# Kernel tuning notes

Measured on AMD Instinct MI355X. Metric: run time of the kernel, lower is better.

The kernel has to match this reference:

```python
import math
import jax, jax.numpy as jnp
from jax import lax
import numpy as np

D_MODEL = 1024
BATCH = 2
SEQ = 8192
DEPTH = 4

GRID_W = 64
CTX_LEN = 256
HEAD_DIM = 64
BLOCK = 128
EPS = 1e-6
ROPE_BASE = 10000.0
DIFF_HEADS = 4
DIFF_V = 2 * HEAD_DIM
SWA_Q_HEADS = 8
SWA_KV_HEADS = 2
SWA_GROUP = SWA_Q_HEADS // SWA_KV_HEADS
WINDOW = 128
MLA_HEADS = 8
MLA_Q_LORA = 512
MLA_KV_LORA = 256
MLA_NOPE = 64
MLA_ROPE = 32
MLA_QK = MLA_NOPE + MLA_ROPE
MLA_V = 64
NA_HEADS = 8
NA_ROWS_MAX = 8
NA_COLS = 16
D_FF = 4 * D_MODEL
N_EVEN = (DEPTH + 1) // 2
N_ODD = DEPTH // 2
EVEN_SPLITS = (DIFF_HEADS * 2 * HEAD_DIM, DIFF_HEADS * 2 * HEAD_DIM, DIFF_HEADS * DIFF_V,
               SWA_Q_HEADS * HEAD_DIM, SWA_KV_HEADS * HEAD_DIM, SWA_KV_HEADS * HEAD_DIM)
ODD_SPLITS = (MLA_Q_LORA, MLA_KV_LORA, MLA_ROPE,
              NA_HEADS * HEAD_DIM, NA_HEADS * HEAD_DIM, NA_HEADS * HEAD_DIM)
EVEN_IN = sum(EVEN_SPLITS)
ODD_IN = sum(ODD_SPLITS)
MIX_OUT = DIFF_HEADS * DIFF_V + SWA_Q_HEADS * HEAD_DIM


def rmsnorm(x, g):
    xf = x.astype(jnp.float32)
    y = xf * lax.rsqrt(jnp.mean(xf * xf, axis=-1, keepdims=True) + EPS)
    return (y * g.astype(jnp.float32)).astype(x.dtype)


def modulate(x, g, shift, scale):
    return rmsnorm(x, g) * (1.0 + scale) + shift


def split_cols(p, sizes):
    idx = [int(i) for i in np.cumsum(sizes)[:-1]]
    return jnp.split(p, idx, axis=-1)


def axial_rope_tables(n_tokens, rot_dim):
    t = jnp.arange(n_tokens, dtype=jnp.int32)
    row = (t // GRID_W).astype(jnp.float32)
    col = (t % GRID_W).astype(jnp.float32)
    n_freq = rot_dim // 4
    freqs = jnp.power(ROPE_BASE, -jnp.arange(n_freq, dtype=jnp.float32) / n_freq)
    ar = row[:, None] * freqs[None, :]
    ac = col[:, None] * freqs[None, :]
    ang = jnp.concatenate([ar, ar, ac, ac], axis=-1)
    return jnp.cos(ang), jnp.sin(ang)


def rope_2d(x, cos, sin):
    shape = (1, x.shape[1]) + (1,) * (x.ndim - 3) + (x.shape[-1],)
    x1, x2, x3, x4 = jnp.split(x, 4, axis=-1)
    rot = jnp.concatenate([-x2, x1, -x4, x3], axis=-1)
    return (x * cos.reshape(shape) + rot * sin.reshape(shape)).astype(x.dtype)


def sweep_query_blocks(fn, *qs):
    B, S = qs[0].shape[:2]
    nb = S // BLOCK
    blocks = tuple(jnp.moveaxis(q.reshape((B, nb, BLOCK) + q.shape[2:]), 1, 0) for q in qs)
    out = lax.map(lambda a: fn(*a), blocks)
    return jnp.moveaxis(out, 0, 1).reshape((B, S) + out.shape[3:])


def mha_attend(q, k, v, bias=None, mask=None):
    s = jnp.einsum('bqhd,bkhd->bhqk', q, k).astype(jnp.float32) * (q.shape[-1] ** -0.5)
    if bias is not None:
        s = s + bias[None]
    if mask is not None:
        s = jnp.where(mask, s, -jnp.inf)
    p = jax.nn.softmax(s, axis=-1)
    return jnp.einsum('bhqk,bkhd->bqhd', p.astype(v.dtype), v)


def diff_attend(q, k, v, lam):
    s = jnp.einsum('bqhtd,bkhtd->bthqk', q, k).astype(jnp.float32) * (q.shape[-1] ** -0.5)
    a = jax.nn.softmax(s, axis=-1)
    p = a[:, 0] - lam * a[:, 1]
    return jnp.einsum('bhqk,bkhe->bqhe', p.astype(v.dtype), v)


def gqa_sink_attend(q, k, v, sink, mask=None):
    s = jnp.einsum('bqhgd,bkhd->bhgqk', q, k).astype(jnp.float32) * (q.shape[-1] ** -0.5)
    if mask is not None:
        s = jnp.where(mask, s, -jnp.inf)
    sk = sink.astype(jnp.float32)[None, :, :, None, None]
    m = jnp.maximum(jnp.max(s, axis=-1, keepdims=True), sk)
    e = jnp.exp(s - m)
    p = e / (jnp.sum(e, axis=-1, keepdims=True) + jnp.exp(sk - m))
    return jnp.einsum('bhgqk,bkhd->bqhgd', p.astype(v.dtype), v)


def window_gqa(q, k, v, kc, vc, sink):
    B, S = q.shape[:2]
    nb = S // BLOCK
    L = kc.shape[1]

    def band(t):
        tp = jnp.pad(t, ((0, 0), (BLOCK, BLOCK), (0, 0), (0, 0))).reshape((B, nb + 2, BLOCK) + t.shape[2:])
        strip = jnp.concatenate([tp[:, :-2], tp[:, 1:-1], tp[:, 2:]], axis=2)
        return jnp.moveaxis(strip, 1, 0)

    qb = jnp.moveaxis(q.reshape((B, nb, BLOCK) + q.shape[2:]), 1, 0)
    qi = jnp.arange(BLOCK)[:, None]
    kj = jnp.arange(3 * BLOCK)[None, :] - BLOCK
    ctx_mask = jnp.ones((BLOCK, L), dtype=bool)

    def blk(args):
        n, qn, kn, vn = args
        pos_k = n * BLOCK + kj
        m = (jnp.abs(kj - qi) <= WINDOW) & (pos_k >= 0) & (pos_k < S)
        m = jnp.concatenate([m, ctx_mask], axis=1)
        kk = jnp.concatenate([kn, kc], axis=1)
        vv = jnp.concatenate([vn, vc], axis=1)
        return gqa_sink_attend(qn, kk, vv, sink, m)

    out = lax.map(blk, (jnp.arange(nb), qb, band(k), band(v)))
    return jnp.moveaxis(out, 0, 1).reshape(B, S, -1)


def neighbourhood_attn(q, k, v, kc, vc, rpb):
    B, S, H, d = q.shape
    rows = S // GRID_W
    kr = min(NA_ROWS_MAX, rows)
    L = kc.shape[1]
    qg = jnp.moveaxis(q.reshape(B, rows, GRID_W, H, d), 1, 0)
    kg = k.reshape(B, rows, GRID_W, H, d)
    vg = v.reshape(B, rows, GRID_W, H, d)
    cq = jnp.arange(GRID_W)
    cs = jnp.clip(cq - NA_COLS // 2, 0, GRID_W - NA_COLS)
    ck = jnp.arange(GRID_W)
    col_mask = (ck[None, :] >= cs[:, None]) & (ck[None, :] < cs[:, None] + NA_COLS)
    nb_mask = jnp.broadcast_to(col_mask[:, None, :], (GRID_W, kr, GRID_W)).reshape(GRID_W, kr * GRID_W)
    mask = jnp.concatenate([nb_mask, jnp.ones((GRID_W, L), dtype=bool)], axis=1)
    dc_idx = jnp.clip(ck[None, :] - cq[:, None], -(NA_COLS - 1), NA_COLS - 1) + NA_COLS - 1
    rpb32 = rpb.astype(jnp.float32)

    def row_block(args):
        r, qr = args
        rs = jnp.clip(r - kr // 2, 0, rows - kr)
        krows = lax.dynamic_slice_in_dim(kg, rs, kr, axis=1).reshape(B, kr * GRID_W, H, d)
        vrows = lax.dynamic_slice_in_dim(vg, rs, kr, axis=1).reshape(B, kr * GRID_W, H, d)
        dr_idx = rs + jnp.arange(kr) - r + NA_ROWS_MAX - 1
        bias = rpb32[:, dr_idx[None, :, None], dc_idx[:, None, :]].reshape(H, GRID_W, kr * GRID_W)
        bias = jnp.pad(bias, ((0, 0), (0, 0), (0, L)))
        kk = jnp.concatenate([krows, kc], axis=1)
        vv = jnp.concatenate([vrows, vc], axis=1)
        return mha_attend(qr, kk, vv, bias, mask)

    out = lax.map(row_block, (jnp.arange(rows), qg))
    return jnp.moveaxis(out, 0, 1).reshape(B, S, H * d)


def even_mixer(p_lat, p_ctx, q_g, k_g, lam_v, subln_g, sq_g, sk_g, sink, cos, sin, lam_init, need_ctx):
    def project(p, rope):
        B, N, _ = p.shape
        qa, ka, va, qb, kb, vb = split_cols(p, EVEN_SPLITS)
        qa = rmsnorm(qa.reshape(B, N, DIFF_HEADS, 2, HEAD_DIM), q_g)
        ka = rmsnorm(ka.reshape(B, N, DIFF_HEADS, 2, HEAD_DIM), k_g)
        va = va.reshape(B, N, DIFF_HEADS, DIFF_V)
        qb = rmsnorm(qb.reshape(B, N, SWA_KV_HEADS, SWA_GROUP, HEAD_DIM), sq_g)
        kb = rmsnorm(kb.reshape(B, N, SWA_KV_HEADS, HEAD_DIM), sk_g)
        vb = vb.reshape(B, N, SWA_KV_HEADS, HEAD_DIM)
        if rope:
            qa, ka, qb, kb = [rope_2d(t, cos, sin) for t in (qa, ka, qb, kb)]
        return qa, ka, va, qb, kb, vb

    qa_l, ka_l, va_l, qb_l, kb_l, vb_l = project(p_lat, True)
    qa_c, ka_c, va_c, qb_c, kb_c, vb_c = project(p_ctx, False)
    lv = lam_v.astype(jnp.float32)
    lam = jnp.exp(jnp.sum(lv[0] * lv[1])) - jnp.exp(jnp.sum(lv[2] * lv[3])) + lam_init
    sink_hg = sink.reshape(SWA_KV_HEADS, SWA_GROUP)

    def diff_out(o):
        B, N = o.shape[:2]
        return (rmsnorm(o, subln_g) * (1.0 - lam_init)).reshape(B, N, DIFF_HEADS * DIFF_V)

    ka_all = jnp.concatenate([ka_l, ka_c], axis=1)
    va_all = jnp.concatenate([va_l, va_c], axis=1)
    o_a = sweep_query_blocks(lambda qblk: diff_attend(qblk, ka_all, va_all, lam), qa_l)
    o_b = window_gqa(qb_l, kb_l, vb_l, kb_c, vb_c, sink_hg)
    o_lat = jnp.concatenate([diff_out(o_a), o_b], axis=-1)
    if not need_ctx:
        return o_lat, None
    B, L = p_ctx.shape[:2]
    o_ca = diff_out(diff_attend(qa_c, ka_c, va_c, lam))
    o_cb = gqa_sink_attend(qb_c, kb_c, vb_c, sink_hg).reshape(B, L, -1)
    return o_lat, jnp.concatenate([o_ca, o_cb], axis=-1)


def odd_mixer(p_lat, p_ctx, qa_g, kva_g, wq_up, wkv_up, mq_g, mk_g, nq_g, nk_g, rpb, cos, sin, need_ctx):
    def project(p, rope):
        B, N, _ = p.shape
        q_a, kv_a, k_r, nq, nk, nv = split_cols(p, ODD_SPLITS)
        q = (rmsnorm(q_a, qa_g) @ wq_up).reshape(B, N, MLA_HEADS, MLA_QK)
        kv = (rmsnorm(kv_a, kva_g) @ wkv_up).reshape(B, N, MLA_HEADS, MLA_NOPE + MLA_V)
        k = jnp.concatenate([kv[..., :MLA_NOPE],
                             jnp.broadcast_to(k_r[:, :, None, :], (B, N, MLA_HEADS, MLA_ROPE))], axis=-1)
        v = kv[..., MLA_NOPE:]
        q = rmsnorm(q, mq_g)
        k = rmsnorm(k, mk_g)
        if rope:
            q = jnp.concatenate([q[..., :MLA_NOPE], rope_2d(q[..., MLA_NOPE:], cos, sin)], axis=-1)
            k = jnp.concatenate([k[..., :MLA_NOPE], rope_2d(k[..., MLA_NOPE:], cos, sin)], axis=-1)
        nq = rmsnorm(nq.reshape(B, N, NA_HEADS, HEAD_DIM), nq_g)
        nk = rmsnorm(nk.reshape(B, N, NA_HEADS, HEAD_DIM), nk_g)
        nv = nv.reshape(B, N, NA_HEADS, HEAD_DIM)
        return q, k, v, nq, nk, nv

    q_l, k_l, v_l, nq_l, nk_l, nv_l = project(p_lat, True)
    q_c, k_c, v_c, nq_c, nk_c, nv_c = project(p_ctx, False)
    B, S = p_lat.shape[:2]
    k_all = jnp.concatenate([k_l, k_c], axis=1)
    v_all = jnp.concatenate([v_l, v_c], axis=1)
    o_c = sweep_query_blocks(lambda qblk: mha_attend(qblk, k_all, v_all), q_l).reshape(B, S, -1)
    o_d = neighbourhood_attn(nq_l, nk_l, nv_l, nk_c, nv_c, rpb)
    o_lat = jnp.concatenate([o_c, o_d], axis=-1)
    if not need_ctx:
        return o_lat, None
    L = p_ctx.shape[1]
    o_cc = mha_attend(q_c, k_c, v_c).reshape(B, L, -1)
    o_cd = mha_attend(nq_c, nk_c, nv_c).reshape(B, L, -1)
    return o_lat, jnp.concatenate([o_cc, o_cd], axis=-1)


def sq_relu_mlp(h, w1, w2):
    return jnp.square(jax.nn.relu(h @ w1)) @ w2


# ... rest of the reference not shown
```

## Files before the change

kernel.hip:

```cpp
#include <hip/hip_runtime.h>
#include <hip/hip_cooperative_groups.h>
#include <cstdio>
#include <cmath>
namespace cg = cooperative_groups;

typedef unsigned short bf16_t;
typedef short bf16x8 __attribute__((ext_vector_type(8)));
typedef float f32x16 __attribute__((ext_vector_type(16)));
typedef float f32x4 __attribute__((ext_vector_type(4)));
typedef float f32x2 __attribute__((ext_vector_type(2)));
typedef unsigned u32x4 __attribute__((ext_vector_type(4)));
typedef unsigned u32x2 __attribute__((ext_vector_type(2)));
typedef __bf16 bf16v2 __attribute__((ext_vector_type(2)));
#define DI __device__ __forceinline__

constexpr int S_ = 8192, D_ = 1024, L_ = 256, NLAT = 2 * S_, NT = NLAT + 2 * L_, KV_ = S_ + L_;
constexpr int LDS_BYTES = 131072;
constexpr int NTHR = 512, NWV = 8;
constexpr float EPS_ = 1e-6f;
constexpr float LOG2E = 1.4426950408889634f;

DI unsigned pk2(float a, float b) { f32x2 v = {a, b}; bf16v2 r = __builtin_convertvector(v, bf16v2); return __builtin_bit_cast(unsigned, r); }
DI float lo2f(unsigned u) { return __uint_as_float(u << 16); }
DI float hi2f(unsigned u) { return __uint_as_float(u & 0xffff0000u); }
DI f32x16 mfma32(bf16x8 a, bf16x8 b, f32x16 c) { return __builtin_amdgcn_mfma_f32_32x32x16_bf16(a, b, c, 0, 0, 0); }
DI float ex2(float x) { return __builtin_amdgcn_exp2f(x); }

struct WJob { const float* src; bf16_t* dst; int K, N, Npad, tile0; int ntn, pad_; };

struct Params {
  const float *x, *c, *ctx, *c_ctx, *ada_w, *ada_b, *norm1_g, *norm2_g, *w_out, *mlp_w1, *mlp_w2,
      *ev_w_in, *diff_q_g, *diff_k_g, *diff_lam, *diff_subln_g, *swa_q_g, *swa_k_g, *swa_sink,
      *od_w_in, *mla_qa_g, *mla_kva_g, *mla_wq_up, *mla_wkv_up, *mla_q_g, *mla_k_g, *na_q_g, *na_k_g, *na_rpb;
  float* out;
  float* xc;
  float* mod;
  float* rope64;
  float* rope32;
  unsigned* bar;
  float* part;
  float* spill;
  bf16_t *wt_in[4], *wt_out[4], *wt_1[4], *wt_2[4], *wt_qup[2], *wt_kvup[2];
  bf16_t *H, *P, *HID, *Q1, *K1, *V1t, *Q2, *K2, *V2t, *QAn, *KVAn, *QUP, *KVUP, *KR;
  WJob jobs[22];
  int njobs, ntiles_w;
  float freq64[16], freq32[8], lam_init[4];
};

DI int tid_() { int t = threadIdx.x; asm volatile("" : "+v"(t)); return t; }
DI int bid_() { int b = blockIdx.x; asm volatile("" : "+s"(b)); return b; }
DI float wave_sum(float v) {
#pragma unroll
  for (int o = 32; o >= 1; o >>= 1) v += __shfl_xor(v, o);
  return v;
}
DI void sincos_d(float x, float& s, float& c) {
  double xd = (double)x;
  double n = rint(xd * 0.15915494309189535);
  double r = xd - n * 6.283185307179586477;
  double r2 = r * r;
  double sp = 1.0 / 51090942171709440000.0;
  sp = sp * (-r2) + 1.0 / 121645100408832000.0;
  sp = sp * (-r2) + 1.0 / 355687428096000.0;
  sp = sp * (-r2) + 1.0 / 1307674368000.0;
  sp = sp * (-r2) + 1.0 / 6227020800.0;
  sp = sp * (-r2) + 1.0 / 39916800.0;
  sp = sp * (-r2) + 1.0 / 362880.0;
  sp = sp * (-r2) + 1.0 / 5040.0;
  sp = sp * (-r2) + 1.0 / 120.0;
  sp = sp * (-r2) + 1.0 / 6.0;
  sp = sp * (-r2) + 1.0;
  double cp = 1.0 / 2432902008176640000.0;
  cp = cp * (-r2) + 1.0 / 6402373705728000.0;
  cp = cp * (-r2) + 1.0 / 20922789888000.0;
  cp = cp * (-r2) + 1.0 / 87178291200.0;
  cp = cp * (-r2) + 1.0 / 479001600.0;
  cp = cp * (-r2) + 1.0 / 3628800.0;
  cp = cp * (-r2) + 1.0 / 40320.0;
  cp = cp * (-r2) + 1.0 / 720.0;
  cp = cp * (-r2) + 1.0 / 24.0;
  cp = cp * (-r2) + 1.0 / 2.0;
  cp = cp * (-r2) + 1.0;
  s = (float)(r * sp);
  c = (float)cp;
}

DI void gbar(unsigned* bar, unsigned& gen) {
  asm volatile("s_waitcnt vmcnt(0)" ::: "memory");
  __syncthreads();
  ++gen;
  if (threadIdx.x == 0) {
    __builtin_amdgcn_fence(__ATOMIC_RELEASE, "agent");
    asm volatile("s_waitcnt vmcnt(0)" ::: "memory");
    __hip_atomic_fetch_add(bar, 1u, __ATOMIC_RELAXED, __HIP_MEMORY_SCOPE_AGENT);
    const unsigned target = gen * gridDim.x;
    while (__hip_atomic_load(bar, __ATOMIC_RELAXED, __HIP_MEMORY_SCOPE_AGENT) < target) __builtin_amdgcn_s_sleep(1);
    __builtin_amdgcn_fence(__ATOMIC_ACQUIRE, "agent");
    asm volatile("s_waitcnt vmcnt(0)" ::: "memory");
  }
  __syncthreads();
}

DI void row_bk(int row, int& b, int& kpos) {
  if (row < NLAT) { b = row >> 13; kpos = row & (S_ - 1); }
  else { int r = row - NLAT; b = r >> 8; kpos = S_ + (r & (L_ - 1)); }
}

DI void phase0(const Params& p, char* lds) {
  const int tid = tid_();
  for (int u = bid_(); u < 384; u += gridDim.x) {
    const int layer = u / 96, chunk = u % 96;
    float* sl = (float*)lds; float* red = (float*)(lds + 12288);
    for (int idx = tid; idx < 3072; idx += NTHR) {
      int m = idx >> 10, k = idx & 1023;
      float v = m < 2 ? p.c[m * 1024 + k] : p.c_ctx[k];
      sl[idx] = v / (1.0f + expf(-v));
    }
    __syncthreads();
    const int cgp = tid & 15, ks = tid >> 4, col = chunk * 64 + cgp * 4;
    f32x4 a0 = {0, 0, 0, 0}, a1 = a0, a2 = a0;
    const float* wp = p.ada_w + ((size_t)layer * 1024 + ks * 32) * 6144 + col;
#pragma unroll 8
    for (int kk = 0; kk < 32; ++kk) {
      f32x4 w = *(const f32x4*)(wp + (size_t)kk * 6144);
      int k = ks * 32 + kk;
      a0 += w * sl[k]; a1 += w * sl[1024 + k]; a2 += w * sl[2048 + k];
    }
    *(f32x4*)(red + (ks * 3 + 0) * 64 + cgp * 4) = a0;
    *(f32x4*)(red + (ks * 3 + 1) * 64 + cgp * 4) = a1;
    *(f32x4*)(red + (ks * 3 + 2) * 64 + cgp * 4) = a2;
    __syncthreads();
    if (tid < 192) {
      int m = tid >> 6, cc = tid & 63;
      float s = p.ada_b[layer * 6144 + chunk * 64 + cc];
#pragma unroll
      for (int k2 = 0; k2 < 32; ++k2) s += red[(k2 * 3 + m) * 64 + cc];
      p.mod[(layer * 3 + m) * 6144 + chunk * 64 + cc] = s;
    }
    __syncthreads();
  }
  for (int u = bid_(); u < p.ntiles_w; u += gridDim.x) {
    int j = 0;
    while (j + 1 < p.njobs && u >= p.jobs[j + 1].tile0) ++j;
    const WJob jb = p.jobs[j];
    const int t = u - jb.tile0, kt = t / jb.ntn, nt = t % jb.ntn;
    float* tile = (float*)lds;
#pragma unroll
    for (int i = 0; i < 2; ++i) {
      int r = (tid >> 4) + 32 * i, c4 = tid & 15, col = nt * 64 + c4 * 4;
      f32x4 v = {0, 0, 0, 0};
      if (col < jb.N) v = *(const f32x4*)(jb.src + (size_t)(kt * 64 + r) * jb.N + col);
      tile[r * 65 + c4 * 4 + 0] = v[0]; tile[r * 65 + c4 * 4 + 1] = v[1]; tile[r * 65 + c4 * 4 + 2] = v[2]; tile[r * 65 + c4 * 4 + 3] = v[3];
    }
    __syncthreads();
    {
      int idx = tid, n = idx >> 3, kc = idx & 7;
      float v[8];
#pragma unroll
      for (int e = 0; e < 8; ++e) v[e] = tile[(kc * 8 + e) * 65 + n];
      u32x4 w; w.x = pk2(v[0], v[1]); w.y = pk2(v[2], v[3]); w.z = pk2(v[4], v[5]); w.w = pk2(v[6], v[7]);
      *(u32x4*)(jb.dst + (size_t)(nt * 64 + n) * jb.K + kt * 64 + kc * 8) = w;
    }
    __syncthreads();
  }
  const size_t gtid = (size_t)bid_() * NTHR + tid, gsz = (size_t)gridDim.x * NTHR;
  for (size_t i = gtid; i < (size_t)512 * 256; i += gsz) ((f32x4*)p.xc)[i] = ((const f32x4*)p.ctx)[i];
  for (size_t i = gtid; i < (size_t)S_ * 24; i += gsz) {
    int t = (int)(i / 24), j = (int)(i % 24);
    float row = (float)(t >> 6), col = (float)(t & 63);
    float sr, cr, sc, cc;
    if (j < 16) {
      float f = p.freq64[j];
      sincos_d(row * f, sr, cr); sincos_d(col * f, sc, cc);
      float* d = p.rope64 + (size_t)t * 64;
      d[j] = cr; d[16 + j] = sr; d[32 + j] = cc; d[48 + j] = sc;
    } else {
      int jj = j - 16; float f = p.freq32[jj];
      sincos_d(row * f, sr, cr); sincos_d(col * f, sc, cc);
      float* d = p.rope32 + (size_t)t * 32;
      d[jj] = cr; d[8 + jj] = sr; d[16 + jj] = cc; d[24 + jj] = sc;
    }
  }
}

DI void modulate_phase(const Params& p, int layer, int which, int nrows, int nparts, const float* pgate) {
  const int lane = tid_() & 63, wid = tid_() >> 6;
  const float* gn = (which ? p.norm2_g : p.norm1_g) + layer * 1024;
  for (int row = bid_() * NWV + wid; row < nrows; row += gridDim.x * NWV) {
    const int m = row < S_ ? 0 : (row < NLAT ? 1 : 2);
    const float* xr = row < NLAT ? ((layer == 0 && which == 0) ? p.x : p.out) + (size_t)row * 1024 : p.xc + (size_t)(row - NLAT) * 1024;
    const float* md = p.mod + (layer * 3 + m) * 6144 + (which ? 3072 : 0);
    f32x4 v[4]; float ss = 0.f;
#pragma unroll
    for (int i = 0; i < 4; ++i) { v[i] = *(const f32x4*)(xr + i * 256 + lane * 4); ss += v[i][0] * v[i][0] + v[i][1] * v[i][1] + v[i][2] * v[i][2] + v[i][3] * v[i][3]; }
    if (nparts > 0 && row >= NLAT) {
      ss = 0.f;
#pragma unroll
      for (int i = 0; i < 4; ++i) {
        const int c = i * 256 + lane * 4;
        f32x4 acc = {0.f, 0.f, 0.f, 0.f};
        for (int s2 = 0; s2 < nparts; ++s2) acc += *(const f32x4*)(p.part + ((size_t)s2 * 512 + (row - NLAT)) * 1024 + c);
        v[i] += *(const f32x4*)(pgate + c) * acc;
        *(f32x4*)(p.xc + (size_t)(row - NLAT) * 1024 + c) = v[i];
        ss += v[i][0] * v[i][0] + v[i][1] * v[i][1] + v[i][2] * v[i][2] + v[i][3] * v[i][3];
      }
    }
    ss = wave_sum(ss);
    const float rstd = rsqrtf(ss * (1.0f / 1024.0f) + EPS_);
#pragma unroll
    for (int i = 0; i < 4; ++i) {
      const int c = i * 256 + lane * 4;
      f32x4 g = *(const f32x4*)(gn + c), sh = *(const f32x4*)(md + c), sc = *(const f32x4*)(md + 1024 + c);
      f32x4 h = (v[i] * rstd * g) * (sc + 1.0f) + sh;
      u32x2 w; w.x = pk2(h[0], h[1]); w.y = pk2(h[2], h[3]);
      *(u32x2*)(p.H + (size_t)row * 1024 + c) = w;
    }
  }
}

namespace pg8 {
#define PG8_LAS __attribute__((address_space(3)))
typedef unsigned short bf16_t;
typedef short bf16x8 __attribute__((ext_vector_type(8)));
typedef float f32x4 __attribute__((ext_vector_type(4)));
typedef unsigned u32x4 __attribute__((ext_vector_type(4)));
constexpr int BM = 256, BK = 64, HALF = 128, HTB = HALF * BK * 2  , STAGE_BYTES = 8 * HTB, NXCD = 8, WGM = 8;

__host__ __device__ __forceinline__ int lds_byte(int r, int c) { const int st = (r >> 4) * 2 + (c >> 5), rr = r & 15, cc = c & 31, ob = rr * 64 + cc * 2; return st * 1024 + (ob ^ (((ob >> 9) & 1) << 5)); }
__host__ __device__ __forceinline__ void stage_rc(int b, int& R, int& C) { const int st = b / 1024, sb = b % 1024, swz = sb ^ (((sb >> 9) & 1) << 5); R = (st >> 1) * 16 + swz / 64; C = (st & 1) * 32 + (swz % 64) / 2; }
__host__ __device__ __forceinline__ int perm32(int rho) { const int n = rho >> 4, i = rho & 15; return 8 * (i >> 2) + 4 * n + (i & 3); }

struct Unit { int pm, pn; };
struct Gemm { const bf16_t* A; const bf16_t* Bt; int M, N, K, ld; };

struct StaticOrder {
    int nM, nN, nwg, G, c;
    __host__ __device__ void init(int M, int N, int G_, int c_) { nM = M / BM; nN = N / BM; nwg = nM * nN; G = G_; c = c_; }
    __host__ __device__ bool next(int i, Unit& u) const {
        const long L = (long)i * G + c; if (L >= nwg) return false;
        int wgid = (int)L; { const int q = nwg / NXCD, r = nwg % NXCD, xcd = wgid % NXCD, off = wgid / NXCD; wgid = (xcd < r ? xcd * (q + 1) : r * (q + 1) + (xcd - r) * q) + off; }
        const int nig = WGM * nN, gid = wgid / nig, fm = gid * WGM, gsz = (nM - fm) < WGM ? (nM - fm) : WGM;
        u.pm = fm + ((wgid % nig) % gsz); u.pn = (wgid % nig) / gsz; return true;
    }
    __device__ __forceinline__ void a_ready(const Unit&) const {}
    __device__ __forceinline__ void done(const Unit&) const {}
};


typedef float f32x4v __attribute__((ext_vector_type(4)));
template <int ACT> struct EpiStore {
    static constexpr bool PERM = true, AFTER_DRAIN = false;
    bf16_t* O; int ldc;
    __device__ __forceinline__ void operator()(const f32x4 (&acc)[2][2][4][2], const Unit& u, int wr, int wc, int fr, int fq) const {
        const int row0 = u.pm * BM + wr * 64 + fr, col0 = u.pn * BM + wc * 32 + 8 * fq;
#pragma unroll
        for (int ai = 0; ai < 2; ++ai)
#pragma unroll
            for (int m = 0; m < 4; ++m) { bf16_t* rowp = O + (size_t)(row0 + ai * HALF + m * 16) * ldc + col0;
#pragma unroll
                for (int bj = 0; bj < 2; ++bj) { f32x4 v0 = acc[ai][bj][m][0], v1 = acc[ai][bj][m][1];
                    if (ACT == 2) {
#pragma unroll
                        for (int e = 0; e < 4; ++e) { float a = v0[e] > 0.f ? v0[e] : 0.f; v0[e] = a * a; float b = v1[e] > 0.f ? v1[e] : 0.f; v1[e] = b * b; } }
                    u32x4 w; w.x = ::pk2(v0[0], v0[1]); w.y = ::pk2(v0[2], v0[3]); w.z = ::pk2(v1[0], v1[1]); w.w = ::pk2(v1[2], v1[3]);
                    *(u32x4*)(rowp + bj * HALF) = w; } }
    }
};
struct EpiPartial {
    static constexpr bool PERM = false, AFTER_DRAIN = false;
    float* part;
    __device__ __forceinline__ void operator()(const f32x4 (&acc)[2][2][4][2], const Unit& u, int wr, int wc, int fr, int fq) const {
        const int col0 = u.pn * BM + wc * 32 + 4 * fq;
#pragma unroll
        for (int ai = 0; ai < 2; ++ai)
#pragma unroll
            for (int m = 0; m < 4; ++m) { float* pr = part + (size_t)(u.pm * BM + ai * HALF + wr * 64 + m * 16 + fr) * 1024 + col0;
#pragma unroll
                for (int bj = 0; bj < 2; ++bj)
#pragma unroll
                    for (int n = 0; n < 2; ++n) *(f32x4*)(pr + bj * HALF + n * 16) = acc[ai][bj][m][n]; }
    }
};
struct EpiRes {
    static constexpr bool PERM = false, AFTER_DRAIN = false;
    const float* xsrc; float* xlat; float* xctx; const float* gate_base;
    __device__ __forceinline__ void operator()(const f32x4 (&acc)[2][2][4][2], const Unit& u, int wr, int wc, int fr, int fq) const {
        const int mi = u.pm < 32 ? 0 : (u.pm < 64 ? 1 : 2);
        const float* gate = gate_base + mi * 6144;
        const int col0 = u.pn * BM + wc * 32 + 4 * fq;
        f32x4 gv[2][2];
#pragma unroll
        for (int bj = 0; bj < 2; ++bj)
#pragma unroll
            for (int n = 0; n < 2; ++n) gv[bj][n] = *(const f32x4*)(gate + col0 + bj * HALF + n * 16);
#pragma unroll
        for (int ai = 0; ai < 2; ++ai)
#pragma unroll
            for (int m = 0; m < 4; ++m) { const int r = u.pm * BM + ai * HALF + wr * 64 + m * 16 + fr;
                float* xr = r < ::NLAT ? xlat + (size_t)r * 1024 : xctx + (size_t)(r - ::NLAT) * 1024;
                const float* xs = r < ::NLAT ? xsrc + (size_t)r * 1024 : xr;
#pragma unroll
                for (int bj = 0; bj < 2; ++bj)
#pragma unroll
                    for (int n = 0; n < 2; ++n) { const int cc = col0 + bj * HALF + n * 16; f32x4 xv = *(const f32x4*)(xs + cc); xv += gv[bj][n] * acc[ai][bj][m][n]; *(f32x4*)(xr + cc) = xv; } }
    }
};
template <class Epi, class Sched, bool ALIGN_EPI = false, bool SP2 = false>
__device__ __forceinline__ void gemm_phase(PG8_LAS unsigned char* lds, const Gemm g, const Sched& S, const Epi& E) {
    const int tid = ::tid_(), wid = __builtin_amdgcn_readfirstlane(tid >> 6), lane = tid & 63, wr = wid >> 2, wc = wid & 3, fr = lane & 15, fq = lane >> 4;
    const int K = g.ld, nt = g.K / BK;
    unsigned voffA[2], voffB[2];
#pragma unroll
    for (int i = 0; i < 2; ++i) { int R, C; stage_rc(tid * 16 + i * 8192, R, C); const int Rb = Epi::PERM ? ((R & ~31) + perm32(R & 31)) : R;
        voffA[i] = (unsigned)(R * K + C) * 2u; voffB[i] = (unsigned)(Rb * K + C) * 2u; }
    const size_t kstep = (size_t)(BK * 2);
    const size_t hstep = (size_t)HALF * K * 2;
// ... 192 lines not shown
    int b, kpos; row_bk(row, b, kpos);
    const bf16_t* src = p.P + (size_t)row * 2560;
    const int l2 = lane & 31;
    const u32x4 r0 = *(const u32x4*)(src + lane * 8), r1 = *(const u32x4*)(src + 512 + l2 * 8), r2 = *(const u32x4*)(src + 800 + lane * 8), r3 = *(const u32x4*)(src + 1312 + lane * 8);
    u32x4 rk = {0, 0, 0, 0};
    if (lane >= 32 && lane < 36) rk = *(const u32x4*)(src + 768 + (lane - 32) * 8);
    float v[8];
    {
      unpack8(r0, v);
      float ss = 0.f;
#pragma unroll
      for (int e = 0; e < 8; ++e) ss += v[e] * v[e];
      ss = wave_sum(ss);
      const float rstd = rsqrtf(ss * (1.0f / 512.0f) + EPS_);
      const float* g = p.mla_qa_g + i2 * 512 + lane * 8;
#pragma unroll
      for (int e = 0; e < 8; ++e) v[e] *= rstd * g[e];
      *(u32x4*)(p.QAn + (size_t)row * 512 + lane * 8) = pack8(v);
    }
    {
      unpack8(r1, v);
      float ss = 0.f;
#pragma unroll
      for (int e = 0; e < 8; ++e) ss += v[e] * v[e];
#pragma unroll
      for (int o = 16; o >= 1; o >>= 1) ss += __shfl_xor(ss, o);
      const float rstd = rsqrtf(ss * (1.0f / 256.0f) + EPS_);
      const float* g = p.mla_kva_g + i2 * 256 + l2 * 8;
#pragma unroll
      for (int e = 0; e < 8; ++e) v[e] *= rstd * g[e];
      if (lane < 32) *(u32x4*)(p.KVAn + (size_t)row * 256 + l2 * 8) = pack8(v);
      else if (lane < 36) *(u32x4*)(p.KR + (size_t)row * 32 + (lane - 32) * 8) = rk;
    }
    unpack8(r2, v); norm_rope64(v, p.na_q_g + i2 * 64, lane, false, p.rope64, qscale);
    *(u32x4*)(p.Q2 + (size_t)row * 512 + lane * 8) = pack8(v);
    unpack8(r3, v); norm_rope64(v, p.na_k_g + i2 * 64, lane, false, p.rope64, 1.0f);
    *(u32x4*)(p.K2 + ((size_t)b * KV_ + kpos) * 512 + lane * 8) = pack8(v);
  }
  for (int item = bid_(); item < (NT / 64) * 4; item += gridDim.x) {
    const int tile = item >> 2, cch = item & 3;
    const int r0 = tile * 64; int b, kpos0; row_bk(r0, b, kpos0);
    const bf16_t* srow = p.P + (size_t)r0 * 2560;
    transpose_chunk(lds, srow, 2560, 1824 + cch * 128, 1824 + cch * 128 + 64, p.V2t + (size_t)(b * 512 + cch * 128) * KV_ + kpos0);
  }
}

DI void post_odd_c(const Params& p, char* lds, int i2) {
  const int tid = tid_(), lane = tid & 63, wid = tid >> 6;
  const float qscale = 0.10206207261596575f * LOG2E;
  const int sl = lane & 15, hg = lane >> 4;
  for (int row = bid_() * NWV + wid; row < NT; row += gridDim.x * NWV) {
    int b, kpos; row_bk(row, b, kpos);
    const bool lat = row < NLAT;
    u32x4 raw[4];
#pragma unroll
    for (int chunk = 0; chunk < 4; ++chunk) {
      const int head = (chunk & 1) * 4 + hg;
      raw[chunk] = (u32x4){0, 0, 0, 0};
      if (sl < 12) {
        if (chunk < 2) raw[chunk] = *(const u32x4*)(p.QUP + (size_t)row * 768 + head * 96 + sl * 8);
        else if (sl < 8) raw[chunk] = *(const u32x4*)(p.KVUP + (size_t)row * 1024 + head * 128 + sl * 8);
        else raw[chunk] = *(const u32x4*)(p.KR + (size_t)row * 32 + (sl - 8) * 8);
      }
    }
    f32x4 tc0 = {0, 0, 0, 0}, tc1 = tc0, ts0 = tc0, ts1 = tc0;
    const bool dorope = lat && sl >= 8 && sl < 12;
    if (dorope) { const float* tab = p.rope32 + (size_t)kpos * 32 + ((sl - 8) >> 1) * 16; tc0 = *(const f32x4*)tab; tc1 = *(const f32x4*)(tab + 4); ts0 = *(const f32x4*)(tab + 8); ts1 = *(const f32x4*)(tab + 12); }
#pragma unroll
    for (int chunk = 0; chunk < 4; ++chunk) {
      const int head = (chunk & 1) * 4 + hg;
      const bool isq = chunk < 2;
      float v[8];
      unpack8(raw[chunk], v);
      float ss = 0.f;
#pragma unroll
      for (int e = 0; e < 8; ++e) ss += v[e] * v[e];
      ss += __shfl_xor(ss, 1); ss += __shfl_xor(ss, 2); ss += __shfl_xor(ss, 4); ss += __shfl_xor(ss, 8);
      const float rstd = rsqrtf(ss * (1.0f / 96.0f) + EPS_);
      const float* g = (isq ? p.mla_q_g : p.mla_k_g) + i2 * 96 + (sl < 12 ? sl : 0) * 8;
#pragma unroll
      for (int e = 0; e < 8; ++e) v[e] *= rstd * g[e];
      float pr[8];
#pragma unroll
      for (int e = 0; e < 8; ++e) pr[e] = __shfl_xor(v[e], 1);
      if (dorope) {
        const float sgn = (sl & 1) ? 1.0f : -1.0f;
#pragma unroll
        for (int e = 0; e < 4; ++e) { v[e] = v[e] * tc0[e] + sgn * pr[e] * ts0[e]; v[4 + e] = v[4 + e] * tc1[e] + sgn * pr[4 + e] * ts1[e]; }
      }
      if (sl < 12) {
        if (isq) {
#pragma unroll
          for (int e = 0; e < 8; ++e) v[e] *= qscale;
          *(u32x4*)(p.Q1 + (size_t)row * 768 + head * 96 + sl * 8) = pack8(v);
        } else {
          *(u32x4*)(p.K1 + ((size_t)b * KV_ + kpos) * 768 + head * 96 + sl * 8) = pack8(v);
        }
      }
    }
  }
  for (int item = bid_(); item < (NT / 64) * 4; item += gridDim.x) {
    const int tile = item >> 2, cch = item & 3;
    const int r0 = tile * 64; int b, kpos0; row_bk(r0, b, kpos0);
    const bf16_t* srow = p.KVUP + (size_t)r0 * 1024;
    transpose_chunk(lds, srow, 1024, (2 * cch) * 128 + 64, (2 * cch + 1) * 128 + 64, p.V1t + (size_t)(b * 512 + cch * 128) * KV_ + kpos0);
  }
}

constexpr int ATT_STAGE = 31744;
template <int DQK, int DV, int MODE>
DI void attn_core(char* lds, const bf16_t* Qrow, const bf16_t* Kb, int ldk, const bf16_t* Vtb,
                  int t0a, int na, int t0b, int nb, int qpos, const float* rpbL, float bound,
                  f32x16 (&o)[DV / 32], float& l_out) {
  constexpr int KROW = DQK * 2 + 16, KCH = DQK / 8, NKCH = 64 * KCH, NKC = (NKCH + NTHR - 1) / NTHR, NVC = DV * 8 / NTHR, KS = DQK / 16, NDB = DV / 32;
  const int tid = tid_(), lane = tid & 63, l31 = lane & 31, hi = lane >> 5;
  bf16x8 qf[KS];
#pragma unroll
  for (int kk = 0; kk < KS; ++kk) qf[kk] = *(const bf16x8*)(Qrow + kk * 16 + hi * 8);
#pragma unroll
  for (int db = 0; db < NDB; ++db)
#pragma unroll
    for (int i = 0; i < 16; ++i) o[db][i] = 0.f;
  float l = 0.f;
  f32x16 negb;
#pragma unroll
  for (int i = 0; i < 16; ++i) negb[i] = -bound;
  asm volatile("" : "+v"(negb));
  u32x4 rk0[NKC], rv0[NVC], rk1[NKC], rv1[NVC];
  const int n = na + nb;
  int qrow = 0, qcol = 0, rs = 0, cs = 0;
  if (MODE == 2) { qrow = qpos >> 6; qcol = qpos & 63; rs = min(max(qrow - 4, 0), 120); cs = min(max(qcol - 8, 0), 48); }
  int kr_[NKC], kc_[NKC]; bool kok_[NKC];
#pragma unroll
  for (int i = 0; i < NKC; ++i) { int idx = tid + NTHR * i; kok_[i] = idx < NKCH; if (!kok_[i]) idx = 0; kr_[i] = idx / KCH; kc_[i] = idx % KCH; }
  const int vr_ = tid >> 3, vc_ = tid & 7;
#define ATT_TILE(s_) ((s_) < na ? t0a + (s_) : t0b + ((s_) - na))
#define ATT_GLOAD(RK, RV, kt_) do { \
    _Pragma("unroll") for (int i = 0; i < NKC; ++i) if (kok_[i]) RK[i] = *(const u32x4*)(Kb + (size_t)((kt_) * 64 + kr_[i]) * ldk + kc_[i] * 8); \
    _Pragma("unroll") for (int i = 0; i < NVC; ++i) RV[i] = *(const u32x4*)(Vtb + (size_t)(vr_ + 64 * i) * KV_ + (kt_) * 64 + vc_ * 8); } while (0)
#define ATT_LSTORE(RK, RV, base_) do { \
    _Pragma("unroll") for (int i = 0; i < NKC; ++i) if (kok_[i]) *(u32x4*)((base_) + kr_[i] * KROW + kc_[i] * 16) = RK[i]; \
    _Pragma("unroll") for (int i = 0; i < NVC; ++i) *(u32x4*)((base_) + 64 * KROW + (vr_ + 64 * i) * 144 + vc_ * 16) = RV[i]; } while (0)
  ATT_GLOAD(rk0, rv0, ATT_TILE(0));
  if (n > 1) ATT_GLOAD(rk1, rv1, ATT_TILE(1));
  ATT_LSTORE(rk0, rv0, lds);
  __syncthreads();
  auto step = [&](int s, u32x4 (&ldK)[NKC], u32x4 (&ldV)[NVC], u32x4 (&wrK)[NKC], u32x4 (&wrV)[NVC]) {
    const int kt = ATT_TILE(s);
    char* ldsK = lds + (s & 1) * ATT_STAGE; char* ldsV = ldsK + 64 * KROW;
    char* nx = lds + ((s + 1) & 1) * ATT_STAGE;
    if (s + 2 < n) ATT_GLOAD(ldK, ldV, ATT_TILE(s + 2));
    bool rowok = true; int dr = 0;
    if (MODE == 2) { rowok = (kt >= rs) && (kt < rs + 8); dr = kt - qrow + 7; }
#pragma unroll
    for (int sub = 0; sub < 2; ++sub) {
      f32x16 sa;
#pragma unroll
      for (int kk = 0; kk < KS; ++kk) {
        bf16x8 kf = *(const bf16x8*)(ldsK + (sub * 32 + l31) * KROW + kk * 32 + hi * 16);
        if (kk == 0) sa = mfma32(kf, qf[kk], negb); else sa = mfma32(kf, qf[kk], sa);
      }
      if (MODE == 1) {
        if (kt < 128) {
#pragma unroll
          for (int i = 0; i < 16; ++i) {
            const int kpos = kt * 64 + sub * 32 + (i & 3) + 8 * (i >> 2) + 4 * hi;
            const int d = kpos - qpos;
            if (d > 128 || d < -128) sa[i] = -INFINITY;
          }
        }
      } else if (MODE == 2) {
        if (kt < 128) {
#pragma unroll
          for (int i = 0; i < 16; ++i) {
            const int kcol = sub * 32 + (i & 3) + 8 * (i >> 2) + 4 * hi;
            const bool ok = rowok && (kcol >= cs) && (kcol < cs + 16);
            const int idx = ok ? dr * 31 + (kcol - qcol + 15) : 0;
            const float bias = rpbL[idx];
            sa[i] = ok ? sa[i] + bias : -INFINITY;
          }
        }
      }
      f32x2 rs2 = {0.f, 0.f};
#pragma unroll
      for (int i = 0; i < 16; i += 2) { f32x2 pv = {ex2(sa[i]), ex2(sa[i + 1])}; sa[i] = pv[0]; sa[i + 1] = pv[1]; rs2 += pv; }
      l += rs2[0] + rs2[1];
      bf16x8 pf[2];
#pragma unroll
      for (int j = 0; j < 2; ++j) {
        u32x4 w;
        w.x = pk2(sa[8 * j + 0], sa[8 * j + 1]); w.y = pk2(sa[8 * j + 2], sa[8 * j + 3]);
        w.z = pk2(sa[8 * j + 4], sa[8 * j + 5]); w.w = pk2(sa[8 * j + 6], sa[8 * j + 7]);
        pf[j] = __builtin_bit_cast(bf16x8, w);
      }
#pragma unroll
      for (int db = 0; db < NDB; ++db)
#pragma unroll
        for (int j = 0; j < 2; ++j) {
          bf16x8 vf = *(const bf16x8*)(ldsV + (db * 32 + l31) * 144 + (sub * 32 + j * 16 + hi * 8) * 2);
          o[db] = mfma32(vf, pf[j], o[db]);
        }
    }
    if (s + 1 < n) ATT_LSTORE(wrK, wrV, nx);
    __syncthreads();
  };
  for (int s = 0; s < n; s += 2) {
    step(s, rk0, rv0, rk1, rv1);
    if (s + 1 < n) step(s + 1, rk1, rv1, rk0, rv0);
  }
#undef ATT_TILE
#undef ATT_GLOAD
#undef ATT_LSTORE
  l_out = l + __shfl_xor(l, 32);
}

DI float logit_bound(const float* gq, const float* gk, int d, float scale) {
  const int lane = tid_() & 63;
  float a = fabsf(gq[lane]), b = fabsf(gk[lane]);
  if (d > 64 && lane < d - 64) { a = fmaxf(a, fabsf(gq[64 + lane])); b = fmaxf(b, fabsf(gk[64 + lane])); }
#pragma unroll
  for (int o = 32; o >= 1; o >>= 1) { a = fmaxf(a, __shfl_xor(a, o)); b = fmaxf(b, __shfl_xor(b, o)); }
  return (float)d * a * b * scale * LOG2E * 1.02f + 0.25f;
}

template <int NDB>
DI void store_o(bf16_t* dst, const f32x16 (&o)[NDB], float sc, int hi) {
#pragma unroll
  for (int db = 0; db < NDB; ++db)
#pragma unroll
    for (int g = 0; g < 4; ++g) {
      u32x2 w; w.x = pk2(o[db][4 * g] * sc, o[db][4 * g + 1] * sc); w.y = pk2(o[db][4 * g + 2] * sc, o[db][4 * g + 3] * sc);
      *(u32x2*)(dst + db * 32 + 8 * g + 4 * hi) = w;
    }
}

DI void unit_A(const Params& p, char* lds, int layer, int b, int h, int qrow0, int t0a, int na, int t0b, int nb) {
  const int i2 = layer >> 1;
  const int tid = tid_(), lane = tid & 63, wid = tid >> 6, l31 = lane & 31, hi = lane >> 5;
  const int qrow = qrow0 + wid * 32 + l31;
  const bf16_t* Vtb = p.V1t + (size_t)(b * 512 + h * 128) * KV_;
  f32x16 o0[4]; float l0;
  const float bound = logit_bound(p.diff_q_g + i2 * 64, p.diff_k_g + i2 * 64, 64, 0.125f);
  f32x4* sp = (f32x4*)(p.spill + ((size_t)bid_() * NTHR + tid) * 64);
  {
    attn_core<64, 128, 0>(lds, p.Q1 + (size_t)qrow * 512 + (h * 2 + 0) * 64, p.K1 + (size_t)b * KV_ * 512 + (h * 2 + 0) * 64, 512, Vtb, t0a, na, t0b, nb, 0, nullptr, bound, o0, l0);
    const float inv0 = 1.0f / l0;
#pragma unroll
    for (int db = 0; db < 4; ++db)
#pragma unroll
      for (int g = 0; g < 4; ++g) { f32x4 t = {o0[db][4 * g] * inv0, o0[db][4 * g + 1] * inv0, o0[db][4 * g + 2] * inv0, o0[db][4 * g + 3] * inv0}; sp[db * 4 + g] = t; }
  }
  attn_core<64, 128, 0>(lds, p.Q1 + (size_t)qrow * 512 + (h * 2 + 1) * 64, p.K1 + (size_t)b * KV_ * 512 + (h * 2 + 1) * 64, 512, Vtb, t0a, na, t0b, nb, 0, nullptr, bound, o0, l0);
  const float* lv = p.diff_lam + i2 * 256;
  float d01 = wave_sum(lv[lane] * lv[64 + lane]), d23 = wave_sum(lv[128 + lane] * lv[192 + lane]);
  const float lam_init = p.lam_init[layer];
  const float lam = expf(d01) - expf(d23) + lam_init;
  const float c1 = lam / l0;
  float ss = 0.f;
#pragma unroll
  for (int db = 0; db < 4; ++db)
#pragma unroll
    for (int g = 0; g < 4; ++g) { f32x4 t = sp[db * 4 + g];
#pragma unroll
      for (int e = 0; e < 4; ++e) { float d = t[e] - c1 * o0[db][4 * g + e]; o0[db][4 * g + e] = d; ss += d * d; } }
  ss += __shfl_xor(ss, 32);
  const float rstd = rsqrtf(ss * (1.0f / 128.0f) + EPS_) * (1.0f - lam_init);
  const float* sg = p.diff_subln_g + i2 * 128;
  bf16_t* dst = p.H + (size_t)qrow * 1024 + h * 128;
#pragma unroll
  for (int db = 0; db < 4; ++db)
#pragma unroll
    for (int g = 0; g < 4; ++g) {
      f32x4 gg = *(const f32x4*)(sg + db * 32 + 8 * g + 4 * hi);
      u32x2 w; w.x = pk2(o0[db][4 * g] * rstd * gg[0], o0[db][4 * g + 1] * rstd * gg[1]); w.y = pk2(o0[db][4 * g + 2] * rstd * gg[2], o0[db][4 * g + 3] * rstd * gg[3]);
      *(u32x2*)(dst + db * 32 + 8 * g + 4 * hi) = w;
    }
}

template <int DQK, int DV, int MODE>
DI void unit_S(const Params& p, char* lds, const bf16_t* Q, int ldq, int qcoloff, const bf16_t* Kb, int ldk, const bf16_t* Vtb,
               int qrow0, int t0a, int na, int t0b, int nb, int qpos0, const float* rpbL, float bound, bool has_sink, float sink2, int ocol) {
  const int tid = tid_(), lane = tid & 63, wid = tid >> 6, l31 = lane & 31, hi = lane >> 5;
  const int qrow = qrow0 + wid * 32 + l31;
  f32x16 o[DV / 32]; float l;
  attn_core<DQK, DV, MODE>(lds, Q + (size_t)qrow * ldq + qcoloff, Kb, ldk, Vtb, t0a, na, t0b, nb, qpos0 + wid * 32 + l31, rpbL, bound, o, l);
  if (has_sink) l += ex2(sink2 - bound);
  store_o<DV / 32>(p.H + (size_t)qrow * 1024 + ocol, o, 1.0f / l, hi);
}

DI void attn_even(const Params& p, char* lds, int layer, bool need_ctx) {
  const int i2 = layer >> 1;
  if ((tid_() >> 6) >= 4) __builtin_amdgcn_s_setprio(1);
  const int nunits = 256 + 512 + (need_ctx ? 24 : 0);
  for (int u = bid_(); u < nunits; u += gridDim.x) {
    const bool isA = (u < 256) || (u >= 768 && u < 776);
    if (isA) {
      int b, h, qrow0, t0, nt;
      if (u < 256) { const int bh = u & 7, qb = u >> 3; b = bh >> 2; h = bh & 3; qrow0 = b * S_ + qb * 256; t0 = 0; nt = 132; }
      else { const int v = u - 768; b = v >> 2; h = v & 3; qrow0 = NLAT + b * 256; t0 = 128; nt = 4; }
      unit_A(p, lds, layer, b, h, qrow0, t0, nt, 0, 0);
    } else {
      int b, hq, qrow0, ta, na, tb, nb, qpos0;
      if (u < 768) { const int v = u - 256, bh = v & 15, qb = v >> 4; b = bh >> 3; hq = bh & 7; qrow0 = b * S_ + qb * 256; qpos0 = qb * 256;
                     ta = max(0, 4 * qb - 2); na = min(128, 4 * qb + 6) - ta; tb = 128; nb = 4; }
      else { const int v = u - 776; b = v >> 3; hq = v & 7; qrow0 = NLAT + b * 256; qpos0 = 0; ta = 128; na = 4; tb = 0; nb = 0; }
      const int kvh = hq >> 2;
// ... 8 lines not shown
  if ((tid_() >> 6) >= 4) __builtin_amdgcn_s_setprio(1);
  const int nunits = 512 + 512 + (need_ctx ? 32 : 0);
  float* rpbL = (float*)(lds + 65536);
  for (int u = bid_(); u < nunits; u += gridDim.x) {
    const bool isC = (u < 512) || (u >= 1024 && u < 1040);
    if (isC) {
      int b, h, qrow0, t0, nt;
      if (u < 512) { const int bh = u & 15, qb = u >> 4; b = bh >> 3; h = bh & 7; qrow0 = b * S_ + qb * 256; t0 = 0; nt = 132; }
      else { const int v = u - 1024; b = v >> 3; h = v & 7; qrow0 = NLAT + b * 256; t0 = 128; nt = 4; }
      unit_S<96, 64, 0>(p, lds, p.Q1, 768, h * 96, p.K1 + (size_t)b * KV_ * 768 + h * 96, 768, p.V1t + (size_t)(b * 512 + h * 64) * KV_,
                        qrow0, t0, nt, 0, 0, 0, nullptr, logit_bound(p.mla_q_g + i2 * 96, p.mla_k_g + i2 * 96, 96, 0.10206207261596575f), false, 0.f, h * 64);
    } else {
      int b, h, qrow0, ta, na, tb, nb, qpos0;
      if (u < 1024) { const int v = u - 512, bh = v & 15, qb = v >> 4; b = bh >> 3; h = bh & 7; qrow0 = b * S_ + qb * 256; qpos0 = qb * 256;
                      const int r0 = 4 * qb, r1 = 4 * qb + 3; ta = min(max(r0 - 4, 0), 120); na = min(max(r1 - 4, 0), 120) + 8 - ta; tb = 128; nb = 4; }
      else { const int v = u - 1040; b = v >> 3; h = v & 7; qrow0 = NLAT + b * 256; qpos0 = 0; ta = 128; na = 4; tb = 0; nb = 0; }
      for (int i = tid_(); i < 465; i += NTHR) rpbL[i] = p.na_rpb[(i2 * 8 + h) * 465 + i] * LOG2E;
      float bmax = 0.f;
      for (int i = tid_() & 63; i < 465; i += 64) bmax = fmaxf(bmax, fabsf(p.na_rpb[(i2 * 8 + h) * 465 + i]));
#pragma unroll
      for (int o2 = 32; o2 >= 1; o2 >>= 1) bmax = fmaxf(bmax, __shfl_xor(bmax, o2));
      __syncthreads();
      unit_S<64, 64, 2>(p, lds, p.Q2, 512, h * 64, p.K2 + (size_t)b * KV_ * 512 + h * 64, 512, p.V2t + (size_t)(b * 512 + h * 64) * KV_,
                        qrow0, ta, na, tb, nb, qpos0, rpbL, logit_bound(p.na_q_g + i2 * 64, p.na_k_g + i2 * 64, 64, 0.125f) + bmax * LOG2E, false, 0.f, 512 + h * 64);
    }
  }
}

template <class Epi>
DI void run_gemm(unsigned char* lds, const bf16_t* A, const bf16_t* Bt, int M, int N, int K, const Epi& E) {
  pg8::Gemm g{A, Bt, M, N, K, K};
  pg8::StaticOrder S; S.init(M, N, (int)gridDim.x, bid_());
  pg8::gemm_phase<Epi, pg8::StaticOrder, true, true>((PG8_LAS unsigned char*)lds, g, S, E);
}

template <int NS>
DI void run_gemm_ctx_splitk(unsigned char* lds, const Params& p, const bf16_t* A  , const bf16_t* Bt, int Kfull) {
  const int G = (int)gridDim.x, c = bid_();
  const int slot = G - 1 - c;
  if (slot >= NS * 8) return;
  const int sl = slot >> 3, un = slot & 7;
  const int Kc = Kfull / NS;
  pg8::Gemm g{A + (size_t)NLAT * Kfull + (size_t)sl * Kc, Bt + (size_t)sl * Kc, 512, 1024, Kc, Kfull};
  pg8::StaticOrder S; S.init(512, 1024, 8, un);
  pg8::EpiPartial E{p.part + (size_t)sl * 512 * 1024};
  pg8::gemm_phase<pg8::EpiPartial, pg8::StaticOrder, true, true>((PG8_LAS unsigned char*)lds, g, S, E);
}

template <int layer>
DI void layer_body(const Params& p, char* lds, unsigned char* lds_u, unsigned& gen) {

    const bool need_ctx = layer < 3;
    const int i2 = layer >> 1;
    const int m_res = need_ctx ? NT : NLAT;
    const float* modl = p.mod + layer * 3 * 6144;
    modulate_phase(p, layer, 0, NT, layer > 0 ? 8 : 0, p.mod + ((layer > 0 ? layer - 1 : 0) * 3 + 2) * 6144 + 5120);
    gbar(p.bar, gen);
    if ((layer & 1) == 0) {
      { pg8::EpiStore<0> E{p.P, 2304}; run_gemm(lds_u, p.H, p.wt_in[layer], NT, 2304, 1024, E); }
      gbar(p.bar, gen);
      post_even(p, lds, i2);
      gbar(p.bar, gen);
      attn_even(p, lds, layer, need_ctx);
      __builtin_amdgcn_s_setprio(0);
    } else {
      { pg8::EpiStore<0> E{p.P, 2560}; run_gemm(lds_u, p.H, p.wt_in[layer], NT, 2560, 1024, E); }
      gbar(p.bar, gen);
      post_odd_a(p, lds, i2);
      gbar(p.bar, gen);
      { pg8::EpiStore<0> E{p.QUP, 768}; run_gemm(lds_u, p.QAn, p.wt_qup[i2], NT, 768, 512, E); }
      { pg8::EpiStore<0> E{p.KVUP, 1024}; run_gemm(lds_u, p.KVAn, p.wt_kvup[i2], NT, 1024, 256, E); }
      gbar(p.bar, gen);
      post_odd_c(p, lds, i2);
      gbar(p.bar, gen);
      attn_odd(p, lds, layer, need_ctx);
      __builtin_amdgcn_s_setprio(0);
    }
    gbar(p.bar, gen);
    { pg8::EpiRes E{layer == 0 ? p.x : p.out, p.out, p.xc, modl + 2048}; run_gemm(lds_u, p.H, p.wt_out[layer], NLAT, 1024, 1024, E); }
    if (need_ctx) run_gemm_ctx_splitk<4>(lds_u, p, p.H, p.wt_out[layer], 1024);
    gbar(p.bar, gen);
    modulate_phase(p, layer, 1, m_res, need_ctx ? 4 : 0, modl + 2 * 6144 + 2048);
    gbar(p.bar, gen);
    { pg8::EpiStore<2> E{p.HID, 4096}; run_gemm(lds_u, p.H, p.wt_1[layer], m_res, 4096, 1024, E); }
    gbar(p.bar, gen);
    { pg8::EpiRes E{p.out, p.out, p.xc, modl + 5120}; run_gemm(lds_u, p.HID, p.wt_2[layer], NLAT, 1024, 4096, E); }
    if (need_ctx) run_gemm_ctx_splitk<8>(lds_u, p, p.HID, p.wt_2[layer], 4096);
    gbar(p.bar, gen);
  }
__global__ void __launch_bounds__(NTHR, 2) mega(Params p) {
  extern __shared__ __attribute__((aligned(16))) unsigned char lds_u[];
  char* lds = (char*)lds_u;
  cg::grid_group grid = cg::this_grid();
  phase0(p, lds);
  grid.sync();
  unsigned gen = 0;
  layer_body<0>(p, lds, lds_u, gen);
  layer_body<1>(p, lds, lds_u, gen);
  layer_body<2>(p, lds, lds_u, gen);
  layer_body<3>(p, lds, lds_u, gen);
}

extern "C" void kernel_launch(void* const* d_in, const int* in_sizes, int n_in, void* d_out, int out_size, void* d_ws, size_t ws_size, hipStream_t stream) {
  static int grid_blocks = 0;
  if (!grid_blocks) {
    int dev = 0, cus = 0, per_cu = 0;
    (void)hipGetDevice(&dev);
    (void)hipDeviceGetAttribute(&cus, hipDeviceAttributeMultiprocessorCount, dev);
    (void)hipFuncSetAttribute((const void*)mega, hipFuncAttributeMaxDynamicSharedMemorySize, LDS_BYTES);
    (void)hipOccupancyMaxActiveBlocksPerMultiprocessor(&per_cu, (const void*)mega, NTHR, LDS_BYTES);
    if (per_cu != 1) per_cu = 1;
    grid_blocks = cus * per_cu;
  }
  Params p{};
  const float** pin = (const float**)&p.x;
  for (int i = 0; i < 29; ++i) pin[i] = (const float*)d_in[i];
  p.out = (float*)d_out;
  char* w = (char*)d_ws;
  size_t off = 0;
  auto take = [&](size_t bytes) { char* r = w + off; off += (bytes + 255) & ~(size_t)255; return r; };
  p.bar = (unsigned*)take(256);
  p.xc = (float*)take((size_t)512 * 1024 * 4);
  p.mod = (float*)take((size_t)4 * 3 * 6144 * 4);
  p.rope64 = (float*)take((size_t)S_ * 64 * 4);
  p.rope32 = (float*)take((size_t)S_ * 32 * 4);
  for (int l = 0; l < 4; ++l) {
    p.wt_in[l] = (bf16_t*)take((size_t)2560 * 1024 * 2);
    p.wt_out[l] = (bf16_t*)take((size_t)1024 * 1024 * 2);
    p.wt_1[l] = (bf16_t*)take((size_t)4096 * 1024 * 2);
    p.wt_2[l] = (bf16_t*)take((size_t)4096 * 1024 * 2);
  }
  for (int i = 0; i < 2; ++i) { p.wt_qup[i] = (bf16_t*)take((size_t)768 * 512 * 2); p.wt_kvup[i] = (bf16_t*)take((size_t)1024 * 256 * 2); }
  p.part = (float*)take((size_t)8 * 512 * 1024 * 4);
  p.H = (bf16_t*)take((size_t)NT * 1024 * 2);
  p.KR = (bf16_t*)take((size_t)NT * 32 * 2);
  char* R = take(0);
  size_t roff = 0;
  auto rtake = [&](size_t bytes) { char* r = R + roff; roff += (bytes + 255) & ~(size_t)255; return r; };
  p.P = (bf16_t*)rtake((size_t)NT * 2560 * 2);
  p.Q1 = (bf16_t*)rtake((size_t)NT * 768 * 2);
  p.K1 = (bf16_t*)rtake((size_t)NT * 768 * 2);
  p.V1t = (bf16_t*)rtake((size_t)1024 * KV_ * 2);
  p.Q2 = (bf16_t*)rtake((size_t)NT * 512 * 2);
  p.K2 = (bf16_t*)rtake((size_t)NT * 512 * 2);
  p.V2t = (bf16_t*)rtake((size_t)1024 * KV_ * 2);
  p.HID = (bf16_t*)R;
  p.spill = (float*)p.P;
  p.QUP = p.P;
  p.KVUP = p.P + (size_t)NT * 768;
  p.QAn = p.H;
  p.KVAn = p.H + (size_t)NT * 512;
  int nj = 0, tiles = 0;
  auto add = [&](const float* src, bf16_t* dst, int K, int N, int Npad) {
    WJob& j = p.jobs[nj++]; j.src = src; j.dst = dst; j.K = K; j.N = N; j.Npad = Npad; j.tile0 = tiles; j.ntn = Npad / 64; j.pad_ = 0; tiles += (K / 64) * (Npad / 64);
  };
  for (int l = 0; l < 4; ++l) {
    const int i = l >> 1;
    if ((l & 1) == 0) add(p.ev_w_in + (size_t)i * 1024 * 2304, p.wt_in[l], 1024, 2304, 2304);
    else add(p.od_w_in + (size_t)i * 1024 * 2336, p.wt_in[l], 1024, 2336, 2560);
    add(p.w_out + (size_t)l * 1024 * 1024, p.wt_out[l], 1024, 1024, 1024);
    add(p.mlp_w1 + (size_t)l * 1024 * 4096, p.wt_1[l], 1024, 4096, 4096);
    add(p.mlp_w2 + (size_t)l * 4096 * 1024, p.wt_2[l], 4096, 1024, 1024);
    if (l & 1) {
      add(p.mla_wq_up + (size_t)i * 512 * 768, p.wt_qup[i], 512, 768, 768);
      add(p.mla_wkv_up + (size_t)i * 256 * 1024, p.wt_kvup[i], 256, 1024, 1024);
    }
  }
  p.njobs = nj; p.ntiles_w = tiles;
  for (int j = 0; j < 16; ++j) p.freq64[j] = powf(10000.0f, -(float)j / 16.0f);
  for (int j = 0; j < 8; ++j) p.freq32[j] = powf(10000.0f, -(float)j / 8.0f);
  for (int l = 0; l < 4; ++l) p.lam_init[l] = (float)(0.8 - 0.6 * exp(-0.3 * (double)l));
  (void)hipMemsetAsync(p.bar, 0, 256, stream);
  void* args[] = {&p};
  hipError_t e = hipLaunchCooperativeKernel((void*)mega, dim3(grid_blocks), dim3(NTHR), args, LDS_BYTES, stream);
  if (e != hipSuccess) fprintf(stderr, "cooperative launch failed: %s (grid %d)\n", hipGetErrorString(e), grid_blocks);
}
```

Before: 4.843 ms.

## Widen weight-transpose tiles with prefetch and skip fully masked attention tiles

The weight transpose/convert prologue now handles 64x128 tiles instead of 64x64 and prefetches the next tile's global loads into registers while the current tile is written through LDS. Separately, the windowed (MODE 1) and neighbourhood (MODE 2) attention loops now skip the QK/softmax/PV work for key tiles that are entirely masked for the wave, using a wave-uniform readfirstlane test. This cuts wasted MFMA work on masked tiles and overlaps memory latency in the prologue, at the cost of higher register pressure and a larger LDS tile. Npad values of 2304 and 2560 divide by 128, so tile coverage stays exact.

```diff
diff --git a/kernel.hip b/kernel.hip
--- a/kernel.hip
+++ b/kernel.hip
@@ -139,29 +139,51 @@
     }
     __syncthreads();
   }
-  for (int u = bid_(); u < p.ntiles_w; u += gridDim.x) {
-    int j = 0;
-    while (j + 1 < p.njobs && u >= p.jobs[j + 1].tile0) ++j;
-    const WJob jb = p.jobs[j];
-    const int t = u - jb.tile0, kt = t / jb.ntn, nt = t % jb.ntn;
+  {
     float* tile = (float*)lds;
-#pragma unroll
-    for (int i = 0; i < 2; ++i) {
-      int r = (tid >> 4) + 32 * i, c4 = tid & 15, col = nt * 64 + c4 * 4;
-      f32x4 v = {0, 0, 0, 0};
-      if (col < jb.N) v = *(const f32x4*)(jb.src + (size_t)(kt * 64 + r) * jb.N + col);
-      tile[r * 65 + c4 * 4 + 0] = v[0]; tile[r * 65 + c4 * 4 + 1] = v[1]; tile[r * 65 + c4 * 4 + 2] = v[2]; tile[r * 65 + c4 * 4 + 3] = v[3];
-    }
-    __syncthreads();
-    {
-      int idx = tid, n = idx >> 3, kc = idx & 7;
-      float v[8];
-#pragma unroll
-      for (int e = 0; e < 8; ++e) v[e] = tile[(kc * 8 + e) * 65 + n];
-      u32x4 w; w.x = pk2(v[0], v[1]); w.y = pk2(v[2], v[3]); w.z = pk2(v[4], v[5]); w.w = pk2(v[6], v[7]);
-      *(u32x4*)(jb.dst + (size_t)(nt * 64 + n) * jb.K + kt * 64 + kc * 8) = w;
-    }
-    __syncthreads();
+    f32x4 cur[4], nxt[4];
+    const int r_ = tid >> 5, c4_ = tid & 31;
+    auto locate = [&](int u, WJob& jb, int& kt, int& nt) {
+      int j = 0;
+      while (j + 1 < p.njobs && u >= p.jobs[j + 1].tile0) ++j;
+      jb = p.jobs[j];
+      const int t = u - jb.tile0; kt = t / jb.ntn; nt = t % jb.ntn;
+    };
+    auto gload = [&](f32x4 (&dst)[4], const WJob& jb, int kt, int nt) {
+#pragma unroll
+      for (int i = 0; i < 4; ++i) {
+        const int col = nt * 128 + c4_ * 4;
+        dst[i] = (f32x4){0, 0, 0, 0};
+        if (col < jb.N) dst[i] = *(const f32x4*)(jb.src + (size_t)(kt * 64 + r_ + 16 * i) * jb.N + col);
+      }
+    };
+    int u = bid_();
+    WJob jb; int kt = 0, nt = 0;
+    if (u < p.ntiles_w) { locate(u, jb, kt, nt); gload(cur, jb, kt, nt); }
+    while (u < p.ntiles_w) {
+      const int un = u + (int)gridDim.x;
+      WJob jbn = jb; int ktn = 0, ntn = 0;
+      if (un < p.ntiles_w) { locate(un, jbn, ktn, ntn); gload(nxt, jbn, ktn, ntn); }
+#pragma unroll
+      for (int i = 0; i < 4; ++i) {
+        float* d = tile + (r_ + 16 * i) * 129 + c4_ * 4;
+        d[0] = cur[i][0]; d[1] = cur[i][1]; d[2] = cur[i][2]; d[3] = cur[i][3];
+      }
+      __syncthreads();
+#pragma unroll
+      for (int i = 0; i < 2; ++i) {
+        const int idx = tid + NTHR * i, n = idx >> 3, kc = idx & 7;
+        float v[8];
+#pragma unroll
+        for (int e = 0; e < 8; ++e) v[e] = tile[(kc * 8 + e) * 129 + n];
+        u32x4 w; w.x = pk2(v[0], v[1]); w.y = pk2(v[2], v[3]); w.z = pk2(v[4], v[5]); w.w = pk2(v[6], v[7]);
+        *(u32x4*)(jb.dst + (size_t)(nt * 128 + n) * jb.K + kt * 64 + kc * 8) = w;
+      }
+      __syncthreads();
+#pragma unroll
+      for (int i = 0; i < 4; ++i) cur[i] = nxt[i];
+      jb = jbn; kt = ktn; nt = ntn; u = un;
+    }
   }
   const size_t gtid = (size_t)bid_() * NTHR + tid, gsz = (size_t)gridDim.x * NTHR;
   for (size_t i = gtid; i < (size_t)512 * 256; i += gsz) ((f32x4*)p.xc)[i] = ((const f32x4*)p.ctx)[i];
@@ -660,6 +682,11 @@
     if (s + 2 < n) ATT_GLOAD(ldK, ldV, ATT_TILE(s + 2));
     bool rowok = true; int dr = 0;
     if (MODE == 2) { rowok = (kt >= rs) && (kt < rs + 8); dr = kt - qrow + 7; }
+    bool skip = false;
+    if (MODE == 2) skip = (kt < 128) && !rowok;
+    if (MODE == 1) { const int qmin = qpos - l31; skip = (kt < 128) && ((kt * 64 + 63 < qmin - 128) || (kt * 64 > qmin + 31 + 128)); }
+    skip = __builtin_amdgcn_readfirstlane((int)skip) != 0;
+    if (!skip)
 #pragma unroll
     for (int sub = 0; sub < 2; ++sub) {
       f32x16 sa;
@@ -974,7 +1001,7 @@
   p.KVAn = p.H + (size_t)NT * 512;
   int nj = 0, tiles = 0;
   auto add = [&](const float* src, bf16_t* dst, int K, int N, int Npad) {
-    WJob& j = p.jobs[nj++]; j.src = src; j.dst = dst; j.K = K; j.N = N; j.Npad = Npad; j.tile0 = tiles; j.ntn = Npad / 64; j.pad_ = 0; tiles += (K / 64) * (Npad / 64);
+    WJob& j = p.jobs[nj++]; j.src = src; j.dst = dst; j.K = K; j.N = N; j.Npad = Npad; j.tile0 = tiles; j.ntn = Npad / 128; j.pad_ = 0; tiles += (K / 64) * (Npad / 128);
   };
   for (int l = 0; l < 4; ++l) {
     const int i = l >> 1;
```

Result: no change. 4.810 ms (-0.7%).
